# Performance work log

Hardware: AMD Instinct MI355X
Metric: run time of the kernel (lower is better)

## Reference

```python
"""One layer of a bidirectional hybrid encoder trunk.

Layer (sandwich RMSNorm around every sub-layer, macaron half-step FFNs):
  x = x + 1/2 * post1(SwiGLU_1(pre1(x)))
  u = pre_mix(x)
  [c_q | c_kv | k_rope_raw | x_pool | gate_logits] = u @ W_in   (one combined input projection)
  y_attn = MLA(c_q, c_kv, k_rope_raw) @ W_o_attn                 (latent attention, decoupled rotary key)
  y_pool = MultiScalePool(x_pool) @ W_o_pool                      (windows 2/4/8/16, centred, minus token)
  g_attn, g_pool = sigmoid(gate_logits)                           (per-channel gates from the input)
  x = x + post_mix(((g_attn * y_attn) + (g_pool * y_pool)) @ W_out)
  x = x + 1/2 * post2(SwiGLU_2(pre2(x)))
  x = final_norm(x)

Inputs: x (BATCH, SEQ, D_MODEL) float32, positions (BATCH, SEQ) int32, per-layer weights with a
leading DEPTH axis. Output: (BATCH, SEQ, D_MODEL).
"""
import math
import jax, jax.numpy as jnp
from jax import lax

D_MODEL = 1024
BATCH = 8
SEQ = 2048
DEPTH = 1

N_HEADS = 8
QK_NOPE_DIM = 128
QK_ROPE_DIM = 64
V_HEAD_DIM = 128
Q_LORA_RANK = 384
KV_LORA_RANK = 256
ROPE_THETA = 10000.0
Q_BLOCK = 128
POOL_WINDOWS = (2, 4, 8, 16)
POOL_GROUP = 128
POOL_WIDTH = POOL_GROUP * len(POOL_WINDOWS)
D_FF = 2816
MACARON_WEIGHT = 0.5
N_BRANCHES = 2
NORM_EPS = 1e-6
IN_OFFSETS = [
    Q_LORA_RANK,
    Q_LORA_RANK + KV_LORA_RANK,
    Q_LORA_RANK + KV_LORA_RANK + QK_ROPE_DIM,
    Q_LORA_RANK + KV_LORA_RANK + QK_ROPE_DIM + POOL_WIDTH,
]
IN_WIDTH = Q_LORA_RANK + KV_LORA_RANK + QK_ROPE_DIM + POOL_WIDTH + N_BRANCHES * D_MODEL


def _rmsnorm(x, g):
    xf = x.astype(jnp.float32)
    y = xf * lax.rsqrt(jnp.mean(xf * xf, axis=-1, keepdims=True) + NORM_EPS)
    return (y * g.astype(jnp.float32)).astype(x.dtype)


def _swiglu(x, w_gate, w_up, w_down):
    return (jax.nn.silu(x @ w_gate) * (x @ w_up)) @ w_down


def _rope(x, cos, sin):
    half = x.shape[-1] // 2
    x1, x2 = x[..., :half], x[..., half:]
    return jnp.concatenate([x1 * cos - x2 * sin, x2 * cos + x1 * sin], axis=-1)


def _mla(c_q, c_kv, k_r, positions, q_a_norm_g, w_uq, kv_a_norm_g, w_uk, w_uv):
    b, s, _ = c_q.shape
    q = (_rmsnorm(c_q, q_a_norm_g) @ w_uq).reshape(b, s, N_HEADS, QK_NOPE_DIM + QK_ROPE_DIM)
    q_nope, q_rope = q[..., :QK_NOPE_DIM], q[..., QK_NOPE_DIM:]
    c_kv = _rmsnorm(c_kv, kv_a_norm_g)
    k_nope = (c_kv @ w_uk).reshape(b, s, N_HEADS, QK_NOPE_DIM)
    v = (c_kv @ w_uv).reshape(b, s, N_HEADS, V_HEAD_DIM)
    inv_freq = ROPE_THETA ** (-jnp.arange(0, QK_ROPE_DIM, 2, dtype=jnp.float32) / QK_ROPE_DIM)
    ang = positions.astype(jnp.float32)[..., None] * inv_freq
    cos = jnp.cos(ang).astype(c_q.dtype)
    sin = jnp.sin(ang).astype(c_q.dtype)
    k_rope = _rope(k_r, cos, sin)
    q_rope = _rope(q_rope, cos[:, :, None, :], sin[:, :, None, :])
    scale = 1.0 / math.sqrt(QK_NOPE_DIM + QK_ROPE_DIM)
    nb = s // Q_BLOCK

    def to_blocks(t):
        return t.reshape(b, nb, Q_BLOCK, *t.shape[2:]).swapaxes(0, 1)

    def attend(qs):
        qn, qr = qs
        logits = (jnp.einsum('bqhd,bkhd->bhqk', qn, k_nope)
                  + jnp.einsum('bqhd,bkd->bhqk', qr, k_rope))
        p = jax.nn.softmax(logits.astype(jnp.float32) * scale, axis=-1).astype(v.dtype)
        return jnp.einsum('bhqk,bkhd->bqhd', p, v)

    o = lax.map(attend, (to_blocks(q_nope), to_blocks(q_rope)))
    return o.swapaxes(0, 1).reshape(b, s, N_HEADS * V_HEAD_DIM)


def _centred_mean(xg, window):
    s = xg.shape[1]
    xf = xg.astype(jnp.float32)
    csum = jnp.concatenate([jnp.zeros_like(xf[:, :1]), jnp.cumsum(xf, axis=1)], axis=1)
    left = window // 2
    right = window - 1 - left
    t = jnp.arange(s)
    lo = jnp.clip(t - left, 0, s)
    hi = jnp.clip(t + right + 1, 0, s)
    total = jnp.take(csum, hi, axis=1) - jnp.take(csum, lo, axis=1)
    count = (hi - lo).astype(jnp.float32)
    return (total / count[None, :, None]).astype(xg.dtype)


def _pool_mixer(xp, pool_w, pool_scale):
    groups = []
    for gi, w in enumerate(POOL_WINDOWS):
        xg = xp[..., gi * POOL_GROUP:(gi + 1) * POOL_GROUP]
        groups.append(_centred_mean(xg, w) - xg)
    d = jnp.stack(groups, axis=2)
    y = jnp.einsum('bsgc,gcd->bsgd', d, pool_w)
    return y.reshape(xp.shape[0], xp.shape[1], POOL_WIDTH) * pool_scale


def setup_inputs(seed: int = 0) -> dict:
    key = jax.random.key(seed)
    ks = list(jax.random.split(key, 32))

    def dense(k, shape, fan_in):
        return jax.random.normal(k, shape, jnp.float32) * (fan_in ** -0.5)

    def gain(k, shape):
        return 1.0 + 0.05 * jax.random.normal(k, shape, jnp.float32)

    L = DEPTH
    return {
        "x": jax.random.normal(ks[0], (BATCH, SEQ, D_MODEL), jnp.float32),
        "positions": jnp.broadcast_to(jnp.arange(SEQ, dtype=jnp.int32), (BATCH, SEQ)),
        "ffn1_pre_g": gain(ks[1], (L, D_MODEL)),
        "ffn1_w_gate": dense(ks[2], (L, D_MODEL, D_FF), D_MODEL),
        "ffn1_w_up": dense(ks[3], (L, D_MODEL, D_FF), D_MODEL),
        "ffn1_w_down": dense(ks[4], (L, D_FF, D_MODEL), D_FF),
        "ffn1_post_g": gain(ks[5], (L, D_MODEL)),
        "mix_pre_g": gain(ks[6], (L, D_MODEL)),
        "w_in": dense(ks[7], (L, D_MODEL, IN_WIDTH), D_MODEL),
        "q_a_norm_g": gain(ks[8], (L, Q_LORA_RANK)),
        "w_uq": dense(ks[9], (L, Q_LORA_RANK, N_HEADS * (QK_NOPE_DIM + QK_ROPE_DIM)), Q_LORA_RANK),
        "kv_a_norm_g": gain(ks[10], (L, KV_LORA_RANK)),
        "w_uk": dense(ks[11], (L, KV_LORA_RANK, N_HEADS * QK_NOPE_DIM), KV_LORA_RANK),
        "w_uv": dense(ks[12], (L, KV_LORA_RANK, N_HEADS * V_HEAD_DIM), KV_LORA_RANK),
        "w_o_attn": dense(ks[13], (L, N_HEADS * V_HEAD_DIM, D_MODEL), N_HEADS * V_HEAD_DIM),
        "pool_w": dense(ks[14], (L, len(POOL_WINDOWS), POOL_GROUP, POOL_GROUP), POOL_GROUP),
        "pool_scale": gain(ks[15], (L, POOL_WIDTH)),
        "w_o_pool": dense(ks[16], (L, POOL_WIDTH, D_MODEL), POOL_WIDTH),
        "w_out": dense(ks[17], (L, D_MODEL, D_MODEL), D_MODEL),
        "mix_post_g": gain(ks[18], (L, D_MODEL)),
        "ffn2_pre_g": gain(ks[19], (L, D_MODEL)),
        "ffn2_w_gate": dense(ks[20], (L, D_MODEL, D_FF), D_MODEL),
        "ffn2_w_up": dense(ks[21], (L, D_MODEL, D_FF), D_MODEL),
        "ffn2_w_down": dense(ks[22], (L, D_FF, D_MODEL), D_FF),
        "ffn2_post_g": gain(ks[23], (L, D_MODEL)),
        "final_g": gain(ks[24], (L, D_MODEL)),
    }


def reference(x, positions, ffn1_pre_g, ffn1_w_gate, ffn1_w_up, ffn1_w_down, ffn1_post_g,
              mix_pre_g, w_in, q_a_norm_g, w_uq, kv_a_norm_g, w_uk, w_uv, w_o_attn,
              pool_w, pool_scale, w_o_pool, w_out, mix_post_g,
              ffn2_pre_g, ffn2_w_gate, ffn2_w_up, ffn2_w_down, ffn2_post_g, final_g):
    for l in range(DEPTH):
        f1 = _swiglu(_rmsnorm(x, ffn1_pre_g[l]), ffn1_w_gate[l], ffn1_w_up[l], ffn1_w_down[l])
        x = x + MACARON_WEIGHT * _rmsnorm(f1, ffn1_post_g[l])

        u = _rmsnorm(x, mix_pre_g[l])
        z = u @ w_in[l]
        c_q, c_kv, k_r, x_pool, gate_logits = jnp.split(z, IN_OFFSETS, axis=-1)
        y_attn = _mla(c_q, c_kv, k_r, positions, q_a_norm_g[l], w_uq[l],
                      kv_a_norm_g[l], w_uk[l], w_uv[l]) @ w_o_attn[l]
        y_pool = _pool_mixer(x_pool, pool_w[l], pool_scale[l]) @ w_o_pool[l]
        g_attn, g_pool = jnp.split(jax.nn.sigmoid(gate_logits), N_BRANCHES, axis=-1)
        mixed = (g_attn * y_attn + g_pool * y_pool) @ w_out[l]
        x = x + _rmsnorm(mixed, mix_post_g[l])

        f2 = _swiglu(_rmsnorm(x, ffn2_pre_g[l]), ffn2_w_gate[l], ffn2_w_up[l], ffn2_w_down[l])
        x = x + MACARON_WEIGHT * _rmsnorm(f2, ffn2_post_g[l])

        x = _rmsnorm(x, final_g[l])
    return x
```

## Files before the change

kernel.hip:

```cpp
#include <hip/hip_runtime.h>
#include <hip/hip_cooperative_groups.h>
#include <cstdio>
#include <cmath>
#include <cstdint>
namespace cg = cooperative_groups;

#define LAS __attribute__((address_space(3)))
typedef unsigned short bf16_t;
typedef short bf16x8 __attribute__((ext_vector_type(8)));
typedef short s16x4 __attribute__((ext_vector_type(4)));
typedef float f32x2 __attribute__((ext_vector_type(2)));
typedef float f32x4 __attribute__((ext_vector_type(4)));
typedef float f32x16 __attribute__((ext_vector_type(16)));
typedef unsigned u32x4 __attribute__((ext_vector_type(4)));
typedef unsigned u32x2 __attribute__((ext_vector_type(2)));

constexpr int DM = 1024, NB = 8, SEQ = 2048, M = NB * SEQ, NH = 8, QL = 384, KVL = 256, DFF = 2816, INW = 3264;
constexpr float EPS = 1e-6f;
constexpr int NTHREADS = 512, NWAVES = 8;
constexpr int LDS_STAGE = 131072, LDS_BYTES = LDS_STAGE + 16;

constexpr size_t MiB = 1048576;
constexpr size_t OFF_WGU = 0;
constexpr size_t OFF_WD = OFF_WGU + (size_t)5632 * 1024 * 2;
constexpr size_t OFF_WIN = OFF_WD + (size_t)1024 * 2816 * 2;
constexpr size_t OFF_WUQ = OFF_WIN + (size_t)3328 * 1024 * 2;
constexpr size_t OFF_WUKV = OFF_WUQ + (size_t)1536 * 384 * 2;
constexpr size_t OFF_WOA = OFF_WUKV + (size_t)2048 * 256 * 2;
constexpr size_t OFF_WP = OFF_WOA + (size_t)1024 * 1024 * 2;
constexpr size_t OFF_WOUT = OFF_WP + (size_t)1024 * 512 * 2;
constexpr size_t OFF_XN = OFF_WOUT + (size_t)1024 * 1024 * 2;
constexpr size_t OFF_R = OFF_XN + 32 * MiB;
constexpr size_t OFF_F = OFF_R;
constexpr size_t OFF_ZF = OFF_R;
constexpr size_t OFF_KV = OFF_R;
constexpr size_t OFF_H = OFF_R + 64 * MiB;
constexpr size_t OFF_O = OFF_R + 64 * MiB;
constexpr size_t OFF_CQN = OFF_R + 80 * MiB;
constexpr size_t OFF_CKVN = OFF_R + 92 * MiB;
constexpr size_t OFF_TAB = OFF_R + 100 * MiB;
constexpr size_t OFF_Q = OFF_R + 104 * MiB;
constexpr size_t OFF_KR = OFF_R + 152 * MiB;
constexpr size_t OFF_G = OFF_R + 96 * MiB;
constexpr size_t OFF_DP = OFF_R + 176 * MiB;
constexpr size_t WS_END = OFF_R + 192 * MiB;
constexpr size_t OFF_BAR = WS_END, OFF_CNT = OFF_BAR + 16384, CTL_BYTES = 16384 + 6 * 16384, OFF_XBUF = OFF_BAR + CTL_BYTES;
static_assert(OFF_XBUF + 6 * (size_t)M * 16 <= 256 * MiB, "workspace");

struct Params {
    const float* x; const int* pos;
    const float *f1_pre, *f1_wg, *f1_wu, *f1_wd, *f1_post;
    const float *mix_pre, *w_in, *qa_g, *w_uq, *kva_g, *w_uk, *w_uv, *w_oa, *pool_w, *pool_scale, *w_op, *w_out, *mix_post;
    const float *f2_pre, *f2_wg, *f2_wu, *f2_wd, *f2_post, *final_g;
    float* out; unsigned char* ws;
    float inv_freq[32];
};

typedef __bf16 bf16x2_t __attribute__((ext_vector_type(2)));
__device__ __forceinline__ unsigned cvt_pk_bf16(float lo, float hi) { const f32x2 v = {lo, hi}; const bf16x2_t r = __builtin_convertvector(v, bf16x2_t); return __builtin_bit_cast(unsigned, r); }
__device__ __forceinline__ float bf_lo(unsigned w) { return __uint_as_float(w << 16); }
__device__ __forceinline__ float bf_hi(unsigned w) { return __uint_as_float(w & 0xffff0000u); }
__device__ __forceinline__ float sigmoidf_fast(float z) { return __builtin_amdgcn_rcpf(1.f + __builtin_amdgcn_exp2f(-1.4426950408889634f * z)); }
__device__ __forceinline__ int fresh_tid() { int t = threadIdx.x; asm volatile("" : "+v"(t)); return t; }
__device__ __forceinline__ float wave_sum(float v) {
#pragma unroll
    for (int o = 1; o < 64; o <<= 1) v += __shfl_xor(v, o);
    return v;
}

namespace pg8 {
constexpr int BM = 256, BK = 64, HALF = 128, HTB = HALF * BK * 2, STAGE_BYTES = 8 * HTB, NXCD = 8, WGM = 8;
__host__ __device__ __forceinline__ int lds_byte(int r, int c) { const int st = (r >> 4) * 2 + (c >> 5), rr = r & 15, cc = c & 31, ob = rr * 64 + cc * 2; return st * 1024 + (ob ^ (((ob >> 9) & 1) << 5)); }
__host__ __device__ __forceinline__ void stage_rc(int b, int& R, int& C) { const int st = b / 1024, sb = b % 1024, swz = sb ^ (((sb >> 9) & 1) << 5); R = (st >> 1) * 16 + swz / 64; C = (st & 1) * 32 + (swz % 64) / 2; }
__host__ __device__ __forceinline__ int perm32(int rho) { const int n = rho >> 4, i = rho & 15; return 8 * (i >> 2) + 4 * n + (i & 3); }
struct Unit { int pm, pn; };
struct Gemm { const bf16_t* A; const bf16_t* Bt; int M, N, K; };
struct StaticOrder {
    int nM, nN, nwg, G, c;
    __device__ void init(int M_, int N_, int G_, int c_) { nM = M_ / BM; nN = N_ / BM; nwg = nM * nN; G = G_; c = c_; }
    __device__ bool next(int i, Unit& u) const {
        const long L = (long)i * G + c; if (L >= nwg) return false;
        int wgid = (int)L; { const int q = nwg / NXCD, r = nwg % NXCD, xcd = wgid % NXCD, off = wgid / NXCD; wgid = (xcd < r ? xcd * (q + 1) : r * (q + 1) + (xcd - r) * q) + off; }
        const int nig = WGM * nN, gid = wgid / nig, fm = gid * WGM, gsz = (nM - fm) < WGM ? (nM - fm) : WGM;
        u.pm = fm + ((wgid % nig) % gsz); u.pn = (wgid % nig) / gsz; return true;
    }
};

template <class Epi>
__device__ __forceinline__ void gemm_phase(LAS unsigned char* lds, const Gemm g, const StaticOrder& S, const Epi& E) {
    const int tid = fresh_tid(), wid = __builtin_amdgcn_readfirstlane(tid >> 6), lane = tid & 63, wr = wid >> 2, wc = wid & 3, fr = lane & 15, fq = lane >> 4;
    const int K = g.K, nt = K / BK;
    unsigned voffA[2], voffB[2];
#pragma unroll
    for (int i = 0; i < 2; ++i) { int R, C; stage_rc(tid * 16 + i * 8192, R, C); const int Rb = Epi::PERM ? ((R & ~31) + perm32(R & 31)) : R;
        voffA[i] = (unsigned)(R * K + C) * 2u; voffB[i] = (unsigned)(Rb * K + C) * 2u; }
    const size_t kstep = (size_t)(BK * 2);
    const size_t hstep = (size_t)HALF * K * 2;
    const size_t tstep = 2 * hstep;
    const unsigned ldsw = (unsigned)wid * 1024u;
    const int aoff = lds_byte(wr * 64 + fr, fq * 8), boff = lds_byte(wc * 32 + fr, fq * 8);
#define PG8_SA(b, h) (((b) * 2 + (h)) * HTB)
#define PG8_SB(b, h) ((4 + (b) * 2 + (h)) * HTB)
#define PG8_STAGE(bufoff, gbase, voff) do { _Pragma("unroll") for (int _i = 0; _i < 2; ++_i) \
        __builtin_amdgcn_global_load_lds((const unsigned*)((const char*)(gbase) + (voff)[_i]), (LAS unsigned*)(lds + (bufoff) + ldsw + _i * 8192), 16, 0, 0); } while (0)
#define PG8_LDA(dst, b, h) do { _Pragma("unroll") for (int m = 0; m < 4; ++m) _Pragma("unroll") for (int k = 0; k < 2; ++k) dst[m][k] = *(const LAS bf16x8*)(lds + PG8_SA(b, h) + aoff + m * 2048 + k * 1024); } while (0)
#define PG8_LDB(dst, b, h) do { _Pragma("unroll") for (int n = 0; n < 2; ++n) _Pragma("unroll") for (int k = 0; k < 2; ++k) dst[n][k] = *(const LAS bf16x8*)(lds + PG8_SB(b, h) + boff + n * 2048 + k * 1024); } while (0)
#define PG8_MMA(ai, bj, At, Bt) do { __builtin_amdgcn_s_setprio(1); _Pragma("unroll") for (int m = 0; m < 4; ++m) _Pragma("unroll") for (int n = 0; n < 2; ++n) _Pragma("unroll") for (int k = 0; k < 2; ++k) \
        acc[ai][bj][m][n] = __builtin_amdgcn_mfma_f32_16x16x32_bf16(Bt[n][k], At[m][k], acc[ai][bj][m][n], 0, 0, 0); __builtin_amdgcn_s_setprio(0); } while (0)
#define PG8_WAIT_V(n) asm volatile("s_waitcnt vmcnt(" #n ")" ::: "memory")
#define PG8_WAIT_L(n) asm volatile("s_waitcnt lgkmcnt(" #n ")" ::: "memory")
#define PG8_BAR __builtin_amdgcn_s_barrier()
#define PG8_SCHED __builtin_amdgcn_sched_barrier(0)
    Unit cur, nxt; int ui = 0;
    if (!S.next(0, cur)) return;
    f32x4 acc[2][2][4][2];
#pragma unroll
    for (int a = 0; a < 2; ++a)
#pragma unroll
        for (int b = 0; b < 2; ++b)
#pragma unroll
            for (int m = 0; m < 4; ++m)
#pragma unroll
                for (int n = 0; n < 2; ++n) acc[a][b][m][n] = (f32x4){0.f, 0.f, 0.f, 0.f};
    bf16x8 At[4][2], B0[2][2], B1[2][2];
    const char* cA = (const char*)g.A + (size_t)cur.pm * tstep; const char* cB = (const char*)g.Bt + (size_t)cur.pn * tstep;
    PG8_STAGE(PG8_SB(0, 0), cB, voffB); PG8_STAGE(PG8_SA(0, 0), cA, voffA); PG8_STAGE(PG8_SB(0, 1), cB + hstep, voffB); PG8_STAGE(PG8_SA(0, 1), cA + hstep, voffA);
    if (wr == 1) PG8_BAR;
    PG8_WAIT_V(4); PG8_BAR;
    PG8_STAGE(PG8_SB(1, 0), cB + kstep, voffB); PG8_STAGE(PG8_SA(1, 0), cA + kstep, voffA); PG8_STAGE(PG8_SB(1, 1), cB + hstep + kstep, voffB);
    PG8_WAIT_V(6); PG8_BAR;
    for (;;) {
        const bool has_next = S.next(ui + 1, nxt);
        const char* nA = has_next ? (const char*)g.A + (size_t)nxt.pm * tstep : cA; const char* nB = has_next ? (const char*)g.Bt + (size_t)nxt.pn * tstep : cB;
        for (int t = 0; t < nt; t += 2) {
            const bool last = (t == nt - 2);
            const char* a1 = cA + (size_t)(t + 1) * kstep;
            const char* a2 = last ? nA : cA + (size_t)(t + 2) * kstep; const char* b2 = last ? nB : cB + (size_t)(t + 2) * kstep;
            const char* a3 = a2 + kstep; const char* b3 = b2 + kstep;
            PG8_LDB(B0, 0, 0); PG8_SCHED; PG8_LDA(At, 0, 0); PG8_STAGE(PG8_SA(1, 1), a1 + hstep, voffA);
            PG8_WAIT_L(8); PG8_BAR; PG8_WAIT_L(0); PG8_MMA(0, 0, At, B0); PG8_BAR; PG8_SCHED;
            PG8_LDB(B1, 0, 1); PG8_STAGE(PG8_SB(0, 0), b2, voffB);
            PG8_BAR; PG8_WAIT_L(0); PG8_MMA(0, 1, At, B1); PG8_BAR;
            PG8_LDA(At, 0, 1); PG8_STAGE(PG8_SA(0, 0), a2, voffA);
            PG8_BAR; PG8_WAIT_L(0); PG8_MMA(1, 0, At, B0); PG8_BAR; PG8_SCHED;
            PG8_STAGE(PG8_SB(0, 1), b2 + hstep, voffB);
            PG8_WAIT_V(6); PG8_BAR; PG8_MMA(1, 1, At, B1); PG8_BAR;
            PG8_LDB(B0, 1, 0); PG8_SCHED; PG8_LDA(At, 1, 0); PG8_STAGE(PG8_SA(0, 1), a2 + hstep, voffA);
            PG8_WAIT_L(8); PG8_BAR; PG8_WAIT_L(0); PG8_MMA(0, 0, At, B0); PG8_BAR; PG8_SCHED;
            PG8_LDB(B1, 1, 1); PG8_STAGE(PG8_SB(1, 0), b3, voffB);
            PG8_BAR; PG8_WAIT_L(0); PG8_MMA(0, 1, At, B1); PG8_BAR;
            PG8_LDA(At, 1, 1); PG8_STAGE(PG8_SA(1, 0), a3, voffA);
            PG8_BAR; PG8_WAIT_L(0); PG8_MMA(1, 0, At, B0); PG8_BAR; PG8_SCHED;
            PG8_STAGE(PG8_SB(1, 1), b3 + hstep, voffB);
            PG8_WAIT_V(6); PG8_BAR; PG8_MMA(1, 1, At, B1); PG8_BAR;
        }
        if constexpr (!Epi::AFTER_DRAIN) { const int t2 = fresh_tid(); E(acc, cur, wr, wc, t2 & 15, (t2 >> 4) & 3); }
        if (!has_next) break;
#pragma unroll
        for (int a = 0; a < 2; ++a)
#pragma unroll
            for (int b = 0; b < 2; ++b)
#pragma unroll
                for (int m = 0; m < 4; ++m)
#pragma unroll
                    for (int n = 0; n < 2; ++n) acc[a][b][m][n] = (f32x4){0.f, 0.f, 0.f, 0.f};
        cur = nxt; cA = nA; cB = nB; ++ui;
    }
    PG8_WAIT_V(0);
    if (wr == 0) PG8_BAR;
    PG8_BAR;
    if constexpr (Epi::AFTER_DRAIN) { const int t2 = fresh_tid(); E.fused(acc, cur, wr, wc, t2 & 15, (t2 >> 4) & 3, lds, t2 >> 6, t2 & 63); }
#undef PG8_SA
#undef PG8_SB
#undef PG8_STAGE
#undef PG8_LDA
#undef PG8_LDB
#undef PG8_MMA
#undef PG8_WAIT_V
#undef PG8_WAIT_L
#undef PG8_BAR
#undef PG8_SCHED
}

typedef f32x4 Acc[2][2][4][2];
struct EpiF32 {
    static constexpr bool PERM = false, AFTER_DRAIN = false;
    float* C; int ldc;
    __device__ __forceinline__ void operator()(const Acc& acc, const Unit& u, int wr, int wc, int fr, int fq) const {
        const int row0 = u.pm * BM + wr * 64 + fr, col0 = u.pn * BM + wc * 32 + 4 * fq;
#pragma unroll
        for (int ai = 0; ai < 2; ++ai)
#pragma unroll
            for (int m = 0; m < 4; ++m) { float* rowp = C + (size_t)(row0 + ai * HALF + m * 16) * ldc + col0;
#pragma unroll
                for (int bj = 0; bj < 2; ++bj)
#pragma unroll
                    for (int n = 0; n < 2; ++n) *(f32x4*)(rowp + bj * HALF + n * 16) = acc[ai][bj][m][n]; }
    }
};
struct EpiBf16 {
    static constexpr bool PERM = true, AFTER_DRAIN = false;
    bf16_t* O; int ldc;
    __device__ __forceinline__ void operator()(const Acc& acc, const Unit& u, int wr, int wc, int fr, int fq) const {
        const int row0 = u.pm * BM + wr * 64 + fr, col0 = u.pn * BM + wc * 32 + 8 * fq;
#pragma unroll
        for (int ai = 0; ai < 2; ++ai)
#pragma unroll
            for (int m = 0; m < 4; ++m) { bf16_t* rowp = O + (size_t)(row0 + ai * HALF + m * 16) * ldc + col0;
#pragma unroll
                for (int bj = 0; bj < 2; ++bj) { const f32x4 v0 = acc[ai][bj][m][0], v1 = acc[ai][bj][m][1];
                    u32x4 w; w.x = cvt_pk_bf16(v0[0], v0[1]); w.y = cvt_pk_bf16(v0[2], v0[3]); w.z = cvt_pk_bf16(v1[0], v1[1]); w.w = cvt_pk_bf16(v1[2], v1[3]);
                    *(u32x4*)(rowp + bj * HALF) = w; } }
    }
};
struct EpiSwiGLU {
    static constexpr bool PERM = true, AFTER_DRAIN = false;
    bf16_t* H;
    __device__ __forceinline__ void operator()(const Acc& acc, const Unit& u, int wr, int wc, int fr, int fq) const {
        const int row0 = u.pm * BM + wr * 64 + fr, col0 = u.pn * HALF + wc * 32 + 8 * fq;
#pragma unroll
        for (int ai = 0; ai < 2; ++ai)
#pragma unroll
            for (int m = 0; m < 4; ++m) { bf16_t* rowp = H + (size_t)(row0 + ai * HALF + m * 16) * DFF + col0;
                float h[8];
#pragma unroll
                for (int n = 0; n < 2; ++n)
#pragma unroll
                    for (int j = 0; j < 4; ++j) { const float gt = acc[ai][0][m][n][j], up = acc[ai][1][m][n][j]; h[n * 4 + j] = gt * sigmoidf_fast(gt) * up; }
                u32x4 w; w.x = cvt_pk_bf16(h[0], h[1]); w.y = cvt_pk_bf16(h[2], h[3]); w.z = cvt_pk_bf16(h[4], h[5]); w.w = cvt_pk_bf16(h[6], h[7]);
                *(u32x4*)rowp = w; }
    }
};
struct EpiGate {
    static constexpr bool PERM = true, AFTER_DRAIN = false;
    bf16_t* G;
    __device__ __forceinline__ void operator()(const Acc& acc, const Unit& u, int wr, int wc, int fr, int fq) const {
        const int row0 = u.pm * BM + wr * 64 + fr, col0 = u.pn * BM + wc * 32 + 8 * fq;
#pragma unroll
        for (int ai = 0; ai < 2; ++ai)
#pragma unroll
            for (int m = 0; m < 4; ++m) { bf16_t* rowp = G + (size_t)(row0 + ai * HALF + m * 16) * 2048 + col0;
#pragma unroll
                for (int bj = 0; bj < 2; ++bj) { const f32x4 v0 = acc[ai][bj][m][0], v1 = acc[ai][bj][m][1];
                    u32x4 w; w.x = cvt_pk_bf16(sigmoidf_fast(v0[0]), sigmoidf_fast(v0[1])); w.y = cvt_pk_bf16(sigmoidf_fast(v0[2]), sigmoidf_fast(v0[3]));
                    w.z = cvt_pk_bf16(sigmoidf_fast(v1[0]), sigmoidf_fast(v1[1])); w.w = cvt_pk_bf16(sigmoidf_fast(v1[2]), sigmoidf_fast(v1[3]));
                    *(u32x4*)(rowp + bj * HALF) = w; } }
    }
};
struct EpiQ {
    static constexpr bool PERM = true, AFTER_DRAIN = false;
    bf16_t* Q; const float* TAB;
    __device__ __forceinline__ void operator()(const Acc& acc, const Unit& u, int wr, int wc, int fr, int fq) const {
        const int row0 = u.pm * BM + wr * 64 + fr, col0 = u.pn * BM + wc * 32 + 8 * fq;
#pragma unroll
        for (int ai = 0; ai < 2; ++ai)
#pragma unroll
            for (int m = 0; m < 4; ++m) { const int row = row0 + ai * HALF + m * 16; bf16_t* rowp = Q + (size_t)row * 1536 + col0;
// ... 327 lines not shown
            asm volatile("s_waitcnt vmcnt(0)" ::: "memory");
        }
    }
    __syncthreads();
}

enum { TR_PLAIN = 0, TR_GU = 1, TR_WIN = 2, TR_UQ = 3, TR_UKV = 4 };
template <int MODE>
__device__ __forceinline__ void tr_job(const float* W0, const float* W1, int K, int Nsrc, int Nout, bf16_t* WT, LAS float* scr, int lane, int gw, int NGW) {
    const int nblk = Nout / 32, nitems = (K / 64) * nblk;
    for (int it = gw; it < nitems; it += NGW) {
        const int kb = it / nblk, nb = it % nblk, k0 = 64 * kb, n0 = 32 * nb, np = n0 + (lane & 31);
        const float* colp;
        if (MODE == TR_PLAIN) colp = W0 + np;
        else if (MODE == TR_GU) { const int t = np >> 8, w = np & 255; colp = (w < 128 ? W0 : W1) + t * 128 + (w & 127); }
        else if (MODE == TR_WIN) colp = np < 1216 ? W0 + np : (np < 1280 ? nullptr : W0 + (np - 64));
        else if (MODE == TR_UQ) { const int h = np / 192, w = np % 192; colp = W0 + (w < 128 ? np : h * 192 + 128 + ((w - 128) >> 1) + ((w - 128) & 1) * 32); }
        else colp = np < 1024 ? W0 + np : W1 + (np - 1024);
        float tv[32];
#pragma unroll
        for (int i = 0; i < 32; ++i) { const int kk = 2 * i + (lane >> 5); tv[i] = colp ? colp[(size_t)(k0 + kk) * Nsrc] : 0.f; }
#pragma unroll
        for (int i = 0; i < 32; ++i) { const int kk = 2 * i + (lane >> 5); scr[kk * 33 + (lane & 31)] = tv[i]; }
        asm volatile("s_waitcnt lgkmcnt(0)" ::: "memory");
        const int c = lane & 7;
#pragma unroll
        for (int j = 0; j < 4; ++j) { const int n = (lane >> 3) + 8 * j; const LAS float* s = scr + (8 * c) * 33 + n;
            u32x4 o; o.x = cvt_pk_bf16(s[0 * 33], s[1 * 33]); o.y = cvt_pk_bf16(s[2 * 33], s[3 * 33]); o.z = cvt_pk_bf16(s[4 * 33], s[5 * 33]); o.w = cvt_pk_bf16(s[6 * 33], s[7 * 33]);
            *(u32x4*)(WT + (size_t)(n0 + n) * K + k0 + 8 * c) = o; }
        asm volatile("s_waitcnt lgkmcnt(0)" ::: "memory");
    }
}

template <int MODE>
__device__ __forceinline__ void rows_phase(const float* xin, const bf16_t* f, float wt, const float* gpost, const float* gnext, float* xout, bf16_t* xn, int gw, int NGW, int lane) {
    for (int row0 = gw; row0 < M; row0 += 2 * NGW) {
        f32x4 xv[2][4]; u32x2 fw[2][4];
#pragma unroll
        for (int r = 0; r < 2; ++r) { const size_t row = (size_t)(row0 + r * NGW);
#pragma unroll
            for (int j = 0; j < 4; ++j) { xv[r][j] = *(const f32x4*)(xin + row * DM + 4 * (lane + 64 * j));
                if (MODE != 0) fw[r][j] = *(const u32x2*)(f + row * DM + 4 * (lane + 64 * j)); } }
#pragma unroll
        for (int r = 0; r < 2; ++r) { const size_t row = (size_t)(row0 + r * NGW);
            if (MODE != 0) {
                f32x4 fv[4]; float ss = 0.f;
#pragma unroll
                for (int j = 0; j < 4; ++j) { fv[j] = (f32x4){bf_lo(fw[r][j].x), bf_hi(fw[r][j].x), bf_lo(fw[r][j].y), bf_hi(fw[r][j].y)}; ss += fv[j].x * fv[j].x + fv[j].y * fv[j].y + fv[j].z * fv[j].z + fv[j].w * fv[j].w; }
                const float rr = wt * __builtin_amdgcn_rsqf(wave_sum(ss) * (1.f / DM) + EPS);
#pragma unroll
                for (int j = 0; j < 4; ++j) { const f32x4 g = *(const f32x4*)(gpost + 4 * (lane + 64 * j)); xv[r][j] = xv[r][j] + fv[j] * g * rr; }
                if (MODE == 1) {
#pragma unroll
                    for (int j = 0; j < 4; ++j) *(f32x4*)(xout + row * DM + 4 * (lane + 64 * j)) = xv[r][j];
                }
            }
            float s2 = 0.f;
#pragma unroll
            for (int j = 0; j < 4; ++j) s2 += xv[r][j].x * xv[r][j].x + xv[r][j].y * xv[r][j].y + xv[r][j].z * xv[r][j].z + xv[r][j].w * xv[r][j].w;
            const float r2 = __builtin_amdgcn_rsqf(wave_sum(s2) * (1.f / DM) + EPS);
#pragma unroll
            for (int j = 0; j < 4; ++j) { const f32x4 g = *(const f32x4*)(gnext + 4 * (lane + 64 * j)); const f32x4 y = xv[r][j] * g * r2;
                if (MODE == 2) *(f32x4*)(xout + row * DM + 4 * (lane + 64 * j)) = y;
                else { u32x2 w; w.x = cvt_pk_bf16(y.x, y.y); w.y = cvt_pk_bf16(y.z, y.w); *(u32x2*)(xn + row * DM + 4 * (lane + 64 * j)) = w; } }
        }
    }
}

__global__ void __launch_bounds__(NTHREADS, 2) fwd_megakernel(Params p) {
    extern __shared__ __attribute__((aligned(16))) unsigned char lds[];
    cg::grid_group grid = cg::this_grid();
    volatile LAS unsigned* bst = (volatile LAS unsigned*)((LAS unsigned char*)lds + LDS_STAGE);
    if (threadIdx.x < 2) bst[threadIdx.x] = 0u;
    __syncthreads();
    const XcdBarrier xbar = xcd_barrier_post((unsigned*)(p.ws + OFF_BAR), bst);
#define GRID_SYNC_CG() do { __builtin_amdgcn_fence(__ATOMIC_RELEASE, "agent"); asm volatile("s_waitcnt vmcnt(0)" ::: "memory"); grid.sync(); \
        __builtin_amdgcn_fence(__ATOMIC_ACQUIRE, "agent"); asm volatile("s_waitcnt vmcnt(0)" ::: "memory"); } while (0)
#define GRID_SYNC() xcd_barrier(xbar)
    const int G = gridDim.x, bid = blockIdx.x, NGW = G * NWAVES;
    LAS unsigned char* ldsl = (LAS unsigned char*)lds;
#define PHASE_IDS() const int tid = fresh_tid(), lane = tid & 63, wave = tid >> 6, gw = bid * NWAVES + wave; LAS float* scr = (LAS float*)(ldsl + wave * 8448); (void)scr; (void)gw; (void)lane
    unsigned char* ws = p.ws;
    bf16_t* Wgu = (bf16_t*)(ws + OFF_WGU); bf16_t* Wd = (bf16_t*)(ws + OFF_WD); bf16_t* Win = (bf16_t*)(ws + OFF_WIN); bf16_t* Wuq = (bf16_t*)(ws + OFF_WUQ);
    bf16_t* Wukv = (bf16_t*)(ws + OFF_WUKV); bf16_t* Woa = (bf16_t*)(ws + OFF_WOA); bf16_t* Wp = (bf16_t*)(ws + OFF_WP); bf16_t* Wout = (bf16_t*)(ws + OFF_WOUT);
    bf16_t* XN = (bf16_t*)(ws + OFF_XN); bf16_t* F = (bf16_t*)(ws + OFF_F); float* ZF = (float*)(ws + OFF_ZF); bf16_t* KV = (bf16_t*)(ws + OFF_KV);
    bf16_t* H = (bf16_t*)(ws + OFF_H); bf16_t* O = (bf16_t*)(ws + OFF_O); bf16_t* CQN = (bf16_t*)(ws + OFF_CQN); bf16_t* CKVN = (bf16_t*)(ws + OFF_CKVN);
    float* TAB = (float*)(ws + OFF_TAB); bf16_t* Q = (bf16_t*)(ws + OFF_Q); bf16_t* KR = (bf16_t*)(ws + OFF_KR); bf16_t* Gt = (bf16_t*)(ws + OFF_G); bf16_t* DP = (bf16_t*)(ws + OFF_DP);
    float* X = p.out;
    float* xbuf0 = (float*)(ws + OFF_XBUF); unsigned* cnt0 = (unsigned*)(ws + OFF_CNT);

    { PHASE_IDS();
    tr_job<TR_GU>(p.f1_wg, p.f1_wu, 1024, DFF, 5632, Wgu, scr, lane, gw, NGW);
    tr_job<TR_PLAIN>(p.f1_wd, nullptr, DFF, 1024, 1024, Wd, scr, lane, gw, NGW);
    rows_phase<0>(p.x, nullptr, 0.f, nullptr, p.f1_pre, nullptr, XN, gw, NGW, lane); }
    GRID_SYNC_CG();

    pg8::StaticOrder S;
    { pg8::Gemm g{XN, Wgu, M, 5632, 1024}; S.init(M, 5632, G, bid); pg8::EpiSwiGLU E{H}; pg8::gemm_phase(ldsl, g, S, E); }
    {
        const int tail0 = (64 * 22) % G;
        if (tail0 != 0 && bid >= tail0) { PHASE_IDS(); const int tb = bid - tail0, nb = G - tail0, tgw = tb * NWAVES + wave, TNGW = nb * NWAVES;
            tr_job<TR_WIN>(p.w_in, nullptr, 1024, INW, 3328, Win, scr, lane, tgw, TNGW);
            tr_job<TR_UQ>(p.w_uq, nullptr, QL, 1536, 1536, Wuq, scr, lane, tgw, TNGW);
            tr_job<TR_UKV>(p.w_uk, p.w_uv, KVL, 1024, 2048, Wukv, scr, lane, tgw, TNGW);
            tr_job<TR_PLAIN>(p.w_oa, nullptr, 1024, 1024, 1024, Woa, scr, lane, tgw, TNGW);
            tr_job<TR_PLAIN>(p.w_out, nullptr, 1024, 1024, 1024, Wout, scr, lane, tgw, TNGW);
    for (int idx = tb * NTHREADS + tid; idx < 65536; idx += nb * NTHREADS) {
            const int n = idx & 1023, c8 = idx >> 10, g = c8 >> 4, cb = (c8 & 15) * 8;
            float a[8];
    #pragma unroll
            for (int i = 0; i < 8; ++i) a[i] = 0.f;
            for (int j0 = 0; j0 < 128; j0 += 8) { float w[8]; f32x4 pw[8][2];
    #pragma unroll
                for (int jj = 0; jj < 8; ++jj) w[jj] = p.w_op[(size_t)(g * 128 + j0 + jj) * 1024 + n] * p.pool_scale[g * 128 + j0 + jj];
    #pragma unroll
                for (int i = 0; i < 8; ++i) { pw[i][0] = *(const f32x4*)(p.pool_w + (size_t)(g * 128 + cb + i) * 128 + j0); pw[i][1] = *(const f32x4*)(p.pool_w + (size_t)(g * 128 + cb + i) * 128 + j0 + 4); }
    #pragma unroll
                for (int i = 0; i < 8; ++i)
    #pragma unroll
                    for (int jj = 0; jj < 8; ++jj) a[i] = fmaf(pw[i][jj >> 2][jj & 3], w[jj], a[i]); }
            u32x4 o; o.x = cvt_pk_bf16(a[0], a[1]); o.y = cvt_pk_bf16(a[2], a[3]); o.z = cvt_pk_bf16(a[4], a[5]); o.w = cvt_pk_bf16(a[6], a[7]);
            *(u32x4*)(Wp + (size_t)n * 512 + c8 * 8) = o;
        }
        }
        else if (tail0 == 0) { PHASE_IDS(); const int tb = bid, nb = G;
            tr_job<TR_WIN>(p.w_in, nullptr, 1024, INW, 3328, Win, scr, lane, gw, NGW);
            tr_job<TR_UQ>(p.w_uq, nullptr, QL, 1536, 1536, Wuq, scr, lane, gw, NGW);
            tr_job<TR_UKV>(p.w_uk, p.w_uv, KVL, 1024, 2048, Wukv, scr, lane, gw, NGW);
            tr_job<TR_PLAIN>(p.w_oa, nullptr, 1024, 1024, 1024, Woa, scr, lane, gw, NGW);
            tr_job<TR_PLAIN>(p.w_out, nullptr, 1024, 1024, 1024, Wout, scr, lane, gw, NGW);
    for (int idx = tb * NTHREADS + tid; idx < 65536; idx += nb * NTHREADS) {
            const int n = idx & 1023, c8 = idx >> 10, g = c8 >> 4, cb = (c8 & 15) * 8;
            float a[8];
    #pragma unroll
            for (int i = 0; i < 8; ++i) a[i] = 0.f;
            for (int j0 = 0; j0 < 128; j0 += 8) { float w[8]; f32x4 pw[8][2];
    #pragma unroll
                for (int jj = 0; jj < 8; ++jj) w[jj] = p.w_op[(size_t)(g * 128 + j0 + jj) * 1024 + n] * p.pool_scale[g * 128 + j0 + jj];
    #pragma unroll
                for (int i = 0; i < 8; ++i) { pw[i][0] = *(const f32x4*)(p.pool_w + (size_t)(g * 128 + cb + i) * 128 + j0); pw[i][1] = *(const f32x4*)(p.pool_w + (size_t)(g * 128 + cb + i) * 128 + j0 + 4); }
    #pragma unroll
                for (int i = 0; i < 8; ++i)
    #pragma unroll
                    for (int jj = 0; jj < 8; ++jj) a[i] = fmaf(pw[i][jj >> 2][jj & 3], w[jj], a[i]); }
            u32x4 o; o.x = cvt_pk_bf16(a[0], a[1]); o.y = cvt_pk_bf16(a[2], a[3]); o.z = cvt_pk_bf16(a[4], a[5]); o.w = cvt_pk_bf16(a[6], a[7]);
            *(u32x4*)(Wp + (size_t)n * 512 + c8 * 8) = o;
        }
        }
    }
    GRID_SYNC();
    { pg8::Gemm g{H, Wd, M, 1024, DFF}; S.init(M, 1024, G, bid);
      pg8::EpiResNorm<false> E{p.x, X, XN, 0.5f, p.f1_post, p.mix_pre, pg8::PanelSumSq{xbuf0, cnt0}, pg8::PanelSumSq{xbuf0 + (size_t)M * 4, cnt0 + 4096}}; pg8::gemm_phase(ldsl, g, S, E); }
    GRID_SYNC();
    { pg8::Gemm g{XN, Win, M, 1280, 1024}; S.init(M, 1280, G, bid); pg8::EpiF32 E{ZF, 1280}; pg8::gemm_phase(ldsl, g, S, E); }
    {
        const int tail0 = (64 * 5) % G; PHASE_IDS();
        if (tail0 != 0 && bid >= tail0) { const int tgw = (bid - tail0) * NWAVES + wave, TNGW = (G - tail0) * NWAVES;
            tr_job<TR_GU>(p.f2_wg, p.f2_wu, 1024, DFF, 5632, Wgu, scr, lane, tgw, TNGW);
            tr_job<TR_PLAIN>(p.f2_wd, nullptr, DFF, 1024, 1024, Wd, scr, lane, tgw, TNGW); }
        else if (tail0 == 0) { tr_job<TR_GU>(p.f2_wg, p.f2_wu, 1024, DFF, 5632, Wgu, scr, lane, gw, NGW); tr_job<TR_PLAIN>(p.f2_wd, nullptr, DFF, 1024, 1024, Wd, scr, lane, gw, NGW); }
    }
    GRID_SYNC();
    { PHASE_IDS();
    for (int row = gw; row < M; row += NGW) {
        const float* z = ZF + (size_t)row * 1280;
        {
            f32x4 a = *(const f32x4*)(z + 4 * lane), b = (f32x4){0.f, 0.f, 0.f, 0.f};
            if (lane < 32) b = *(const f32x4*)(z + 4 * (lane + 64));
            float ss = a.x * a.x + a.y * a.y + a.z * a.z + a.w * a.w + b.x * b.x + b.y * b.y + b.z * b.z + b.w * b.w;
            const float r = __builtin_amdgcn_rsqf(wave_sum(ss) * (1.f / QL) + EPS);
            { const f32x4 g = *(const f32x4*)(p.qa_g + 4 * lane); const f32x4 y = a * g * r; u32x2 w; w.x = cvt_pk_bf16(y.x, y.y); w.y = cvt_pk_bf16(y.z, y.w); *(u32x2*)(CQN + (size_t)row * QL + 4 * lane) = w; }
            if (lane < 32) { const f32x4 g = *(const f32x4*)(p.qa_g + 4 * (lane + 64)); const f32x4 y = b * g * r; u32x2 w; w.x = cvt_pk_bf16(y.x, y.y); w.y = cvt_pk_bf16(y.z, y.w); *(u32x2*)(CQN + (size_t)row * QL + 4 * (lane + 64)) = w; }
        }
        {
            const f32x4 a = *(const f32x4*)(z + 384 + 4 * lane);
            const float ss = a.x * a.x + a.y * a.y + a.z * a.z + a.w * a.w;
            const float r = __builtin_amdgcn_rsqf(wave_sum(ss) * (1.f / KVL) + EPS);
            const f32x4 g = *(const f32x4*)(p.kva_g + 4 * lane); const f32x4 y = a * g * r; u32x2 w; w.x = cvt_pk_bf16(y.x, y.y); w.y = cvt_pk_bf16(y.z, y.w); *(u32x2*)(CKVN + (size_t)row * KVL + 4 * lane) = w;
        }
        if (lane < 32) {
            const float x1 = z[640 + lane], x2 = z[672 + lane];
            const float ang = (float)p.pos[row] * p.inv_freq[lane];
            const double ad = (double)ang; const double kq = rint(ad * 0.15915494309189535); const float red = (float)(ad - kq * 6.283185307179586);
            const float cs = __cosf(red), sn = __sinf(red);
            TAB[(size_t)row * 64 + lane] = cs; TAB[(size_t)row * 64 + 32 + lane] = sn;
            *(unsigned*)(KR + (size_t)row * 64 + 2 * lane) = cvt_pk_bf16(x1 * cs - x2 * sn, x2 * cs + x1 * sn);
        }
        {
            const int t = row & (SEQ - 1), g = lane >> 4, wnd = 2 << g, lo = max(t - (wnd >> 1), 0), hi = min(t + wnd - (wnd >> 1), SEQ);
            const float* zp = z + 704 + 8 * lane;
            f32x4 s0 = (f32x4){0.f, 0.f, 0.f, 0.f}, s1 = s0;
            for (int dt = -8; dt < 8; ++dt) { const int tt = t + dt;
                if (tt >= lo && tt < hi) { const float* q = zp + (long)dt * 1280; s0 = s0 + *(const f32x4*)q; s1 = s1 + *(const f32x4*)(q + 4); } }
            const float inv = 1.f / (float)(hi - lo);
            const f32x4 c0 = *(const f32x4*)zp, c1 = *(const f32x4*)(zp + 4);
            const f32x4 d0 = s0 * inv - c0, d1 = s1 * inv - c1;
            u32x4 w; w.x = cvt_pk_bf16(d0.x, d0.y); w.y = cvt_pk_bf16(d0.z, d0.w); w.z = cvt_pk_bf16(d1.x, d1.y); w.w = cvt_pk_bf16(d1.z, d1.w);
            *(u32x4*)(DP + (size_t)row * 512 + 8 * lane) = w;
        }
    } }
    GRID_SYNC();
    { pg8::Gemm g{CQN, Wuq, M, 1536, QL}; S.init(M, 1536, G, bid); pg8::EpiQ E{Q, TAB}; pg8::gemm_phase(ldsl, g, S, E); }
    { pg8::Gemm g{CKVN, Wukv, M, 2048, KVL}; S.init(M, 2048, G, bid); pg8::EpiBf16 E{KV, 2048}; pg8::gemm_phase(ldsl, g, S, E); }
    GRID_SYNC();
    {
        const int vcu = (bid & 7) * (G >> 3) + (bid >> 3);
        for (int it = vcu; it < NB * NH * (SEQ / 256); it += G) {
            const int qb = it & 7, h = (it >> 3) & 7, b = it >> 6;
            const size_t tok0 = (size_t)b * SEQ;
            att::attn_body(Q + (tok0 + qb * 256) * 1536 + h * 192, KV + tok0 * 2048 + h * 128, KR + tok0 * 64, KV + tok0 * 2048 + 1024 + h * 128,
                           O + (tok0 + qb * 256) * 1024 + h * 128, SEQ, (char*)lds);
            __syncthreads();
        }
    }
    GRID_SYNC();
    { pg8::Gemm g{XN, Win + (size_t)1280 * 1024, M, 2048, 1024}; S.init(M, 2048, G, bid); pg8::EpiGate E{Gt}; pg8::gemm_phase(ldsl, g, S, E); }
    GRID_SYNC();
    { pg8::Gemm g{O, Woa, M, 1024, 1024}; S.init(M, 1024, G, bid); pg8::EpiT1 E{Gt, F}; pg8::gemm_phase(ldsl, g, S, E); }
    { pg8::Gemm g{DP, Wp, M, 1024, 512}; S.init(M, 1024, G, bid); pg8::EpiMX E{Gt, F, XN}; pg8::gemm_phase(ldsl, g, S, E); }
    GRID_SYNC();
    { pg8::Gemm g{XN, Wout, M, 1024, 1024}; S.init(M, 1024, G, bid);
      pg8::EpiResNorm<false> E{X, X, XN, 1.0f, p.mix_post, p.f2_pre, pg8::PanelSumSq{xbuf0 + (size_t)M * 8, cnt0 + 2 * 4096}, pg8::PanelSumSq{xbuf0 + (size_t)M * 12, cnt0 + 3 * 4096}}; pg8::gemm_phase(ldsl, g, S, E); }
    GRID_SYNC();
    { pg8::Gemm g{XN, Wgu, M, 5632, 1024}; S.init(M, 5632, G, bid); pg8::EpiSwiGLU E{H}; pg8::gemm_phase(ldsl, g, S, E); }
    GRID_SYNC();
    { pg8::Gemm g{H, Wd, M, 1024, DFF}; S.init(M, 1024, G, bid);
      pg8::EpiResNorm<true> E{X, X, nullptr, 0.5f, p.f2_post, p.final_g, pg8::PanelSumSq{xbuf0 + (size_t)M * 16, cnt0 + 4 * 4096}, pg8::PanelSumSq{xbuf0 + (size_t)M * 20, cnt0 + 5 * 4096}}; pg8::gemm_phase(ldsl, g, S, E); }
}

extern "C" void kernel_launch(void* const* d_in, const int* in_sizes, int n_in, void* d_out, int out_size, void* d_ws, size_t ws_size, hipStream_t stream) {
    static int grid_blocks = 0;
    if (grid_blocks == 0) {
        if (n_in != 26 || in_sizes[0] != M * DM || out_size != M * DM || ws_size < WS_END) { fprintf(stderr, "kernel_launch: shape mismatch n_in %d in0 %d out %d ws %zu\n", n_in, n_in > 0 ? in_sizes[0] : -1, out_size, ws_size); grid_blocks = -1; return; }
        int dev = 0, cus = 0, per_cu = 0;
        (void)hipGetDevice(&dev);
        (void)hipDeviceGetAttribute(&cus, hipDeviceAttributeMultiprocessorCount, dev);
        if (hipFuncSetAttribute((const void*)fwd_megakernel, hipFuncAttributeMaxDynamicSharedMemorySize, LDS_BYTES) != hipSuccess) { fprintf(stderr, "kernel_launch: hipFuncSetAttribute failed\n"); grid_blocks = -1; return; }
        if (hipOccupancyMaxActiveBlocksPerMultiprocessor(&per_cu, (const void*)fwd_megakernel, NTHREADS, LDS_BYTES) != hipSuccess || per_cu < 1) { fprintf(stderr, "kernel_launch: occupancy query failed (%d)\n", per_cu); (void)hipGetLastError(); per_cu = 1; }
        grid_blocks = cus * 1;
        if (grid_blocks != 256) { fprintf(stderr, "kernel_launch: built for 256 CUs (one workgroup each), device has %d\n", cus); grid_blocks = -1; return; }
    }
    if (grid_blocks < 0) return;
    Params p{};
    p.x = (const float*)d_in[0]; p.pos = (const int*)d_in[1];
    p.f1_pre = (const float*)d_in[2]; p.f1_wg = (const float*)d_in[3]; p.f1_wu = (const float*)d_in[4]; p.f1_wd = (const float*)d_in[5]; p.f1_post = (const float*)d_in[6];
    p.mix_pre = (const float*)d_in[7]; p.w_in = (const float*)d_in[8]; p.qa_g = (const float*)d_in[9]; p.w_uq = (const float*)d_in[10]; p.kva_g = (const float*)d_in[11];
    p.w_uk = (const float*)d_in[12]; p.w_uv = (const float*)d_in[13]; p.w_oa = (const float*)d_in[14]; p.pool_w = (const float*)d_in[15]; p.pool_scale = (const float*)d_in[16];
    p.w_op = (const float*)d_in[17]; p.w_out = (const float*)d_in[18]; p.mix_post = (const float*)d_in[19];
    p.f2_pre = (const float*)d_in[20]; p.f2_wg = (const float*)d_in[21]; p.f2_wu = (const float*)d_in[22]; p.f2_wd = (const float*)d_in[23]; p.f2_post = (const float*)d_in[24]; p.final_g = (const float*)d_in[25];
    p.out = (float*)d_out; p.ws = (unsigned char*)d_ws;
    for (int i = 0; i < 32; ++i) p.inv_freq[i] = (float)pow(10000.0, -(2.0 * i) / 64.0);
    if (hipMemsetAsync((char*)d_ws + OFF_BAR, 0, CTL_BYTES, stream) != hipSuccess) { fprintf(stderr, "kernel_launch: memset failed\n"); return; }
    void* args[] = {&p};
    hipError_t e = hipLaunchCooperativeKernel((const void*)fwd_megakernel, dim3(grid_blocks), dim3(NTHREADS), args, LDS_BYTES, stream);
    if (e != hipSuccess) fprintf(stderr, "cooperative launch failed: %s (grid %d)\n", hipGetErrorString(e), grid_blocks);
}
```

Baseline: 1.289 ms.

## Store input-projection output as bf16 and rework the post-projection row phase

The first input-projection GEMM now writes its 1280-wide output as bf16 instead of fp32. The row-wise phase that follows now reads bf16 and fuses the q/kv RMSNorms into a single pass where each lane covers 8 elements. The pool window sum is rewritten as predicated, unrolled loads, and rows are assigned to waves in contiguous chunks. The GEMM staging code keeps one offset plus a 64-row stride instead of two precomputed offsets, which saves registers. Intermediate traffic roughly halves, but the latents and pool inputs lose precision before normalisation and pooling.

```diff
diff --git a/kernel.hip b/kernel.hip
--- a/kernel.hip
+++ b/kernel.hip
@@ -90,10 +90,10 @@
 __device__ __forceinline__ void gemm_phase(LAS unsigned char* lds, const Gemm g, const StaticOrder& S, const Epi& E) {
     const int tid = fresh_tid(), wid = __builtin_amdgcn_readfirstlane(tid >> 6), lane = tid & 63, wr = wid >> 2, wc = wid & 3, fr = lane & 15, fq = lane >> 4;
     const int K = g.K, nt = K / BK;
-    unsigned voffA[2], voffB[2];
-#pragma unroll
-    for (int i = 0; i < 2; ++i) { int R, C; stage_rc(tid * 16 + i * 8192, R, C); const int Rb = Epi::PERM ? ((R & ~31) + perm32(R & 31)) : R;
-        voffA[i] = (unsigned)(R * K + C) * 2u; voffB[i] = (unsigned)(Rb * K + C) * 2u; }
+    unsigned voffA, voffB;
+    { int R, C; stage_rc(tid * 16, R, C); const int Rb = Epi::PERM ? ((R & ~31) + perm32(R & 31)) : R;
+      voffA = (unsigned)(R * K + C) * 2u; voffB = (unsigned)(Rb * K + C) * 2u; }
+    const size_t rstep64 = (size_t)64 * K * 2;
     const size_t kstep = (size_t)(BK * 2);
     const size_t hstep = (size_t)HALF * K * 2;
     const size_t tstep = 2 * hstep;
@@ -102,7 +102,7 @@
 #define PG8_SA(b, h) (((b) * 2 + (h)) * HTB)
 #define PG8_SB(b, h) ((4 + (b) * 2 + (h)) * HTB)
 #define PG8_STAGE(bufoff, gbase, voff) do { _Pragma("unroll") for (int _i = 0; _i < 2; ++_i) \
-        __builtin_amdgcn_global_load_lds((const unsigned*)((const char*)(gbase) + (voff)[_i]), (LAS unsigned*)(lds + (bufoff) + ldsw + _i * 8192), 16, 0, 0); } while (0)
+        __builtin_amdgcn_global_load_lds((const unsigned*)((const char*)(gbase) + _i * rstep64 + (voff)), (LAS unsigned*)(lds + (bufoff) + ldsw + _i * 8192), 16, 0, 0); } while (0)
 #define PG8_LDA(dst, b, h) do { _Pragma("unroll") for (int m = 0; m < 4; ++m) _Pragma("unroll") for (int k = 0; k < 2; ++k) dst[m][k] = *(const LAS bf16x8*)(lds + PG8_SA(b, h) + aoff + m * 2048 + k * 1024); } while (0)
 #define PG8_LDB(dst, b, h) do { _Pragma("unroll") for (int n = 0; n < 2; ++n) _Pragma("unroll") for (int k = 0; k < 2; ++k) dst[n][k] = *(const LAS bf16x8*)(lds + PG8_SB(b, h) + boff + n * 2048 + k * 1024); } while (0)
 #define PG8_MMA(ai, bj, At, Bt) do { __builtin_amdgcn_s_setprio(1); _Pragma("unroll") for (int m = 0; m < 4; ++m) _Pragma("unroll") for (int n = 0; n < 2; ++n) _Pragma("unroll") for (int k = 0; k < 2; ++k) \
@@ -736,7 +736,7 @@
     { pg8::Gemm g{H, Wd, M, 1024, DFF}; S.init(M, 1024, G, bid);
       pg8::EpiResNorm<false> E{p.x, X, XN, 0.5f, p.f1_post, p.mix_pre, pg8::PanelSumSq{xbuf0, cnt0}, pg8::PanelSumSq{xbuf0 + (size_t)M * 4, cnt0 + 4096}}; pg8::gemm_phase(ldsl, g, S, E); }
     GRID_SYNC();
-    { pg8::Gemm g{XN, Win, M, 1280, 1024}; S.init(M, 1280, G, bid); pg8::EpiF32 E{ZF, 1280}; pg8::gemm_phase(ldsl, g, S, E); }
+    { pg8::Gemm g{XN, Win, M, 1280, 1024}; S.init(M, 1280, G, bid); pg8::EpiBf16 E{(bf16_t*)ZF, 1280}; pg8::gemm_phase(ldsl, g, S, E); }
     {
         const int tail0 = (64 * 5) % G; PHASE_IDS();
         if (tail0 != 0 && bid >= tail0) { const int tgw = (bid - tail0) * NWAVES + wave, TNGW = (G - tail0) * NWAVES;
@@ -746,41 +746,55 @@
     }
     GRID_SYNC();
     { PHASE_IDS();
-    for (int row = gw; row < M; row += NGW) {
-        const float* z = ZF + (size_t)row * 1280;
+    const bf16_t* ZB = (const bf16_t*)ZF;
+    const int t_g = lane >> 4, wnd = 2 << t_g;
+    for (int k = 0; k < M / (NWAVES * 256); ++k) { const int row = gw * (M / (NWAVES * 256)) + k;
+        const bf16_t* z = ZB + (size_t)row * 1280;
+        const u32x4 qa = *(const u32x4*)(z + 8 * lane);
+        u32x4 qb = (u32x4){0u, 0u, 0u, 0u}; if (lane < 16) qb = *(const u32x4*)(z + 512 + 8 * lane);
+        const u32x4 pc = *(const u32x4*)(z + 704 + 8 * lane);
+        float kx1 = 0.f, kx2 = 0.f; int pos = 0;
+        if (lane < 32) { kx1 = bf_lo((unsigned)z[640 + lane]); kx2 = bf_lo((unsigned)z[672 + lane]); pos = p.pos[row]; }
+        const int t = row & (SEQ - 1), lo = max(t - (wnd >> 1), 0), hi = min(t + wnd - (wnd >> 1), SEQ);
+        float sacc[8];
+#pragma unroll
+        for (int i = 0; i < 8; ++i) sacc[i] = 0.f;
+#pragma unroll
+        for (int hb = 0; hb < 2; ++hb) { u32x4 nb[8]; float wv[8];
+#pragma unroll
+            for (int d = 0; d < 8; ++d) { const int tt = t - 8 + hb * 8 + d; const bool ok = (tt >= lo) && (tt < hi); wv[d] = ok ? 1.f : 0.f;
+                nb[d] = *(const u32x4*)(z + 704 + 8 * lane + (long)(ok ? (tt - t) : 0) * 1280); }
+#pragma unroll
+            for (int d = 0; d < 8; ++d) { sacc[0] = fmaf(wv[d], bf_lo(nb[d].x), sacc[0]); sacc[1] = fmaf(wv[d], bf_hi(nb[d].x), sacc[1]); sacc[2] = fmaf(wv[d], bf_lo(nb[d].y), sacc[2]); sacc[3] = fmaf(wv[d], bf_hi(nb[d].y), sacc[3]);
+                sacc[4] = fmaf(wv[d], bf_lo(nb[d].z), sacc[4]); sacc[5] = fmaf(wv[d], bf_hi(nb[d].z), sacc[5]); sacc[6] = fmaf(wv[d], bf_lo(nb[d].w), sacc[6]); sacc[7] = fmaf(wv[d], bf_hi(nb[d].w), sacc[7]); } }
         {
-            f32x4 a = *(const f32x4*)(z + 4 * lane), b = (f32x4){0.f, 0.f, 0.f, 0.f};
-            if (lane < 32) b = *(const f32x4*)(z + 4 * (lane + 64));
-            float ss = a.x * a.x + a.y * a.y + a.z * a.z + a.w * a.w + b.x * b.x + b.y * b.y + b.z * b.z + b.w * b.w;
-            const float r = __builtin_amdgcn_rsqf(wave_sum(ss) * (1.f / QL) + EPS);
-            { const f32x4 g = *(const f32x4*)(p.qa_g + 4 * lane); const f32x4 y = a * g * r; u32x2 w; w.x = cvt_pk_bf16(y.x, y.y); w.y = cvt_pk_bf16(y.z, y.w); *(u32x2*)(CQN + (size_t)row * QL + 4 * lane) = w; }
-            if (lane < 32) { const f32x4 g = *(const f32x4*)(p.qa_g + 4 * (lane + 64)); const f32x4 y = b * g * r; u32x2 w; w.x = cvt_pk_bf16(y.x, y.y); w.y = cvt_pk_bf16(y.z, y.w); *(u32x2*)(CQN + (size_t)row * QL + 4 * (lane + 64)) = w; }
-        }
+            const float inv = 1.f / (float)(hi - lo);
+            u32x4 w; w.x = cvt_pk_bf16(sacc[0] * inv - bf_lo(pc.x), sacc[1] * inv - bf_hi(pc.x)); w.y = cvt_pk_bf16(sacc[2] * inv - bf_lo(pc.y), sacc[3] * inv - bf_hi(pc.y));
+            w.z = cvt_pk_bf16(sacc[4] * inv - bf_lo(pc.z), sacc[5] * inv - bf_hi(pc.z)); w.w = cvt_pk_bf16(sacc[6] * inv - bf_lo(pc.w), sacc[7] * inv - bf_hi(pc.w));
+            *(u32x4*)(DP + (size_t)row * 512 + 8 * lane) = w; }
         {
-            const f32x4 a = *(const f32x4*)(z + 384 + 4 * lane);
-            const float ss = a.x * a.x + a.y * a.y + a.z * a.z + a.w * a.w;
-            const float r = __builtin_amdgcn_rsqf(wave_sum(ss) * (1.f / KVL) + EPS);
-            const f32x4 g = *(const f32x4*)(p.kva_g + 4 * lane); const f32x4 y = a * g * r; u32x2 w; w.x = cvt_pk_bf16(y.x, y.y); w.y = cvt_pk_bf16(y.z, y.w); *(u32x2*)(CKVN + (size_t)row * KVL + 4 * lane) = w;
+            float va[8] = {bf_lo(qa.x), bf_hi(qa.x), bf_lo(qa.y), bf_hi(qa.y), bf_lo(qa.z), bf_hi(qa.z), bf_lo(qa.w), bf_hi(qa.w)};
+            float vb[8] = {bf_lo(qb.x), bf_hi(qb.x), bf_lo(qb.y), bf_hi(qb.y), bf_lo(qb.z), bf_hi(qb.z), bf_lo(qb.w), bf_hi(qb.w)};
+            float sa = 0.f, sb = 0.f;
+#pragma unroll
+            for (int i = 0; i < 8; ++i) { sa = fmaf(va[i], va[i], sa); sb = fmaf(vb[i], vb[i], sb); }
+            const float ssq = wave_sum(lane < 48 ? sa : 0.f), sskv = wave_sum((lane >= 48 ? sa : 0.f) + sb);
+            const float rq = __builtin_amdgcn_rsqf(ssq * (1.f / QL) + EPS), rkv = __builtin_amdgcn_rsqf(sskv * (1.f / KVL) + EPS);
+            const float* ga = lane < 48 ? p.qa_g + 8 * lane : p.kva_g + 8 * (lane - 48); const float ra = lane < 48 ? rq : rkv;
+            const f32x4 g0 = *(const f32x4*)ga, g1 = *(const f32x4*)(ga + 4);
+            u32x4 w; w.x = cvt_pk_bf16(va[0] * g0.x * ra, va[1] * g0.y * ra); w.y = cvt_pk_bf16(va[2] * g0.z * ra, va[3] * g0.w * ra); w.z = cvt_pk_bf16(va[4] * g1.x * ra, va[5] * g1.y * ra); w.w = cvt_pk_bf16(va[6] * g1.z * ra, va[7] * g1.w * ra);
+            bf16_t* dst = lane < 48 ? CQN + (size_t)row * QL + 8 * lane : CKVN + (size_t)row * KVL + 8 * (lane - 48);
+            *(u32x4*)dst = w;
+            if (lane < 16) { const f32x4 h0 = *(const f32x4*)(p.kva_g + 128 + 8 * lane), h1 = *(const f32x4*)(p.kva_g + 132 + 8 * lane);
+                u32x4 w2; w2.x = cvt_pk_bf16(vb[0] * h0.x * rkv, vb[1] * h0.y * rkv); w2.y = cvt_pk_bf16(vb[2] * h0.z * rkv, vb[3] * h0.w * rkv); w2.z = cvt_pk_bf16(vb[4] * h1.x * rkv, vb[5] * h1.y * rkv); w2.w = cvt_pk_bf16(vb[6] * h1.z * rkv, vb[7] * h1.w * rkv);
+                *(u32x4*)(CKVN + (size_t)row * KVL + 128 + 8 * lane) = w2; }
         }
         if (lane < 32) {
-            const float x1 = z[640 + lane], x2 = z[672 + lane];
-            const float ang = (float)p.pos[row] * p.inv_freq[lane];
+            const float ang = (float)pos * p.inv_freq[lane];
             const double ad = (double)ang; const double kq = rint(ad * 0.15915494309189535); const float red = (float)(ad - kq * 6.283185307179586);
             const float cs = __cosf(red), sn = __sinf(red);
             TAB[(size_t)row * 64 + lane] = cs; TAB[(size_t)row * 64 + 32 + lane] = sn;
-            *(unsigned*)(KR + (size_t)row * 64 + 2 * lane) = cvt_pk_bf16(x1 * cs - x2 * sn, x2 * cs + x1 * sn);
-        }
-        {
-            const int t = row & (SEQ - 1), g = lane >> 4, wnd = 2 << g, lo = max(t - (wnd >> 1), 0), hi = min(t + wnd - (wnd >> 1), SEQ);
-            const float* zp = z + 704 + 8 * lane;
-            f32x4 s0 = (f32x4){0.f, 0.f, 0.f, 0.f}, s1 = s0;
-            for (int dt = -8; dt < 8; ++dt) { const int tt = t + dt;
-                if (tt >= lo && tt < hi) { const float* q = zp + (long)dt * 1280; s0 = s0 + *(const f32x4*)q; s1 = s1 + *(const f32x4*)(q + 4); } }
-            const float inv = 1.f / (float)(hi - lo);
-            const f32x4 c0 = *(const f32x4*)zp, c1 = *(const f32x4*)(zp + 4);
-            const f32x4 d0 = s0 * inv - c0, d1 = s1 * inv - c1;
-            u32x4 w; w.x = cvt_pk_bf16(d0.x, d0.y); w.y = cvt_pk_bf16(d0.z, d0.w); w.z = cvt_pk_bf16(d1.x, d1.y); w.w = cvt_pk_bf16(d1.z, d1.w);
-            *(u32x4*)(DP + (size_t)row * 512 + 8 * lane) = w;
+            *(unsigned*)(KR + (size_t)row * 64 + 2 * lane) = cvt_pk_bf16(kx1 * cs - kx2 * sn, kx2 * cs + kx1 * sn);
         }
     } }
     GRID_SYNC();
```

New measurement: 1.247 ms. -3.2%, faster.
